# Optimization experiments

Hardware: AMD Instinct MI355X
Metric: run time of the kernel (lower is better)

## Reference

```python
"""Hybrid bidirectional encoder trunk (DEPTH layers), applied with the same weights to two request groups.

Even layers: pre-RMSNorm -> one combined input projection whose columns are split into
  [q | k | v] for 2-D neighbourhood attention (mixer A, QK-norm + learned 2-D relative bias) and
  [x0 | x1 | v] for a bidirectional order-2 Hyena operator (mixer B, width-3 centred short conv,
  implicit long filters, FFT convolution); outputs concatenated -> one output projection -> residual.
Odd layers: pre-RMSNorm -> chunked gMLP spatial gating (mixer C, unmasked 128x128 per head group) -> residual.
Every layer: pre-RMSNorm -> squared-ReLU MLP (4*D_MODEL) -> residual.

Inputs : x_prompt (BATCH, SEQ, D_MODEL), x_sample (DEC_BATCH, DEC_SEQ, D_MODEL), weights.
Outputs: (y_prompt (BATCH, SEQ, D_MODEL), y_sample (DEC_BATCH, DEC_SEQ, D_MODEL)).
"""
import math
import jax, jax.numpy as jnp
from jax import lax

D_MODEL = 2048
BATCH = 8
SEQ = 4096
DEPTH = 4
DEC_BATCH = 2
DEC_SEQ = 4096

GRID_W = 64
WIN_H = 8
WIN_W = 16
DH = 128
H_A = D_MODEL // 256
D_A = H_A * DH
D_B = D_MODEL // 2
EMB = 33
FO = 64
FAST_DECAY = 0.3
SLOW_DECAY = 1.5
DECAY_TARGET = 1e-2
D_C = D_MODEL
G_C = 8
DG_C = D_C // G_C
CHUNK = 128
D_FF = 4 * D_MODEL
N_EVEN = (DEPTH + 1) // 2
N_ODD = DEPTH // 2
D_IN_AB = 3 * D_A + 3 * D_B
D_MIX_AB = D_A + D_B
EPS = 1e-6


def rmsnorm(x, g):
    xf = x.astype(jnp.float32)
    y = xf * lax.rsqrt(jnp.mean(xf * xf, axis=-1, keepdims=True) + EPS) * g.astype(jnp.float32)
    return y.astype(x.dtype)


def neighbourhood_attention(q, k, v, q_gain, k_gain, rpb):
    B, L, H, Dh = q.shape
    rows = L // GRID_W
    kh = min(WIN_H, rows)
    q = (rmsnorm(q, q_gain) * (Dh ** -0.5)).reshape(B, rows, GRID_W, H, Dh)
    k = rmsnorm(k, k_gain).reshape(B, rows, GRID_W, H, Dh)
    v = v.reshape(B, rows, GRID_W, H, Dh)
    col = jnp.arange(GRID_W)
    cs = jnp.clip(col - WIN_W // 2, 0, GRID_W - WIN_W)
    qc, kc = col[:, None], col[None, :]
    col_ok = (kc >= cs[:, None]) & (kc < cs[:, None] + WIN_W)
    dc = jnp.clip(kc - qc, -(WIN_W - 1), WIN_W - 1) + WIN_W - 1
    bias_c = rpb.astype(jnp.float32)[:, :, dc]
    bias_c = jnp.where(col_ok, bias_c, -jnp.inf)

    def row_block(r):
        rs = jnp.clip(r - kh // 2, 0, rows - kh)
        q_r = lax.dynamic_index_in_dim(q, r, axis=1, keepdims=False)
        k_r = lax.dynamic_slice_in_dim(k, rs, kh, axis=1)
        v_r = lax.dynamic_slice_in_dim(v, rs, kh, axis=1)
        dr = rs + jnp.arange(kh) - r + WIN_H - 1
        bias = jnp.take(bias_c, dr, axis=1).transpose(0, 2, 1, 3)
        s = jnp.einsum('bqhd,bikhd->bhqik', q_r, k_r).astype(jnp.float32) + bias
        p = jax.nn.softmax(s.reshape(B, H, GRID_W, kh * GRID_W), axis=-1)
        p = p.reshape(B, H, GRID_W, kh, GRID_W).astype(v.dtype)
        return jnp.einsum('bhqik,bikhd->bqhd', p, v_r)

    o = lax.map(row_block, jnp.arange(rows))
    return o.transpose(1, 0, 2, 3, 4).reshape(B, L, H * Dh)


def short_conv3(z, w, b):
    zp = jnp.pad(z, ((0, 0), (1, 1), (0, 0)))
    return zp[:, :-2] * w[0] + zp[:, 1:-1] * w[1] + zp[:, 2:] * w[2] + b


def hyena_kernel(L, f_w1, f_b1, f_w2, f_b2, f_w3, f_b3, f_wout, f_freq):
    f32 = jnp.float32
    t = jnp.linspace(0.0, 1.0, L, dtype=f32)[:, None]
    bands = (EMB - 1) // 2
    w = 2.0 * math.pi * jnp.arange(L, dtype=f32)[:, None] / L
    f = jnp.linspace(1e-4, bands - 1, bands, dtype=f32)[None, :]
    z = jnp.concatenate([t, jnp.cos(f * w), -jnp.sin(f * w)], axis=-1)
    fr = f_freq.astype(f32)
    h = jnp.sin(fr * (z @ f_w1.astype(f32) + f_b1.astype(f32)))
    h = jnp.sin(fr * (h @ f_w2.astype(f32) + f_b2.astype(f32)))
    h = jnp.sin(fr * (h @ f_w3.astype(f32) + f_b3.astype(f32)))
    h = h @ f_wout.astype(f32)
    deltas = jnp.abs(jnp.linspace(math.log(DECAY_TARGET) / FAST_DECAY,
                                  math.log(DECAY_TARGET) / SLOW_DECAY, D_B, dtype=f32))
    decay = jnp.exp(-t * deltas)
    h_fwd = h[:, :D_B] * decay
    h_bwd = h[:, D_B:] * decay
    kern = jnp.concatenate([h_fwd, jnp.zeros((1, D_B), f32), h_bwd[:0:-1]], axis=0)
    return kern / jnp.sum(jnp.abs(kern), axis=0, keepdims=True)


def hyena(z, kern, h_bias):
    B, L, _ = z.shape
    x0, x1, v = jnp.split(z, 3, axis=-1)
    u = (v * x1).astype(jnp.float32)
    y = jnp.fft.irfft(jnp.fft.rfft(u, n=2 * L, axis=1) * jnp.fft.rfft(kern, axis=0)[None],
                      n=2 * L, axis=1)[:, :L]
    y = y + u * h_bias.astype(jnp.float32)
    return (y * x0.astype(jnp.float32)).astype(z.dtype)


def mixer_ab(h, w_in, sc_w, sc_b, q_gain, k_gain, rpb, f_w1, f_b1, f_w2, f_b2, f_w3, f_b3,
             f_wout, f_freq, h_bias, w_out):
    B, L, _ = h.shape
    p = h @ w_in
    q = p[..., :D_A].reshape(B, L, H_A, DH)
    k = p[..., D_A:2 * D_A].reshape(B, L, H_A, DH)
    v = p[..., 2 * D_A:3 * D_A].reshape(B, L, H_A, DH)
    a = neighbourhood_attention(q, k, v, q_gain, k_gain, rpb)
    z = short_conv3(p[..., 3 * D_A:], sc_w, sc_b)
    kern = hyena_kernel(L, f_w1, f_b1, f_w2, f_b2, f_w3, f_b3, f_wout, f_freq)
    b = hyena(z, kern, h_bias)
    return jnp.concatenate([a, b], axis=-1) @ w_out


def mixer_c(h, w_in, v_gain, w_s, b_s, w_out):
    B, L, _ = h.shape
    zz = jax.nn.gelu(h @ w_in)
    u, v = jnp.split(zz, 2, axis=-1)
    v = rmsnorm(v, v_gain).reshape(B, L // CHUNK, CHUNK, G_C, DG_C)
    s = jnp.einsum('gpq,bnqgc->bnpgc', w_s, v) + b_s.T[None, None, :, :, None]
    return (u * s.reshape(B, L, D_C)) @ w_out


def mlp_sqrelu(h, w1, w2):
    return jnp.square(jax.nn.relu(h @ w1)) @ w2


def trunk(x, norm_mix, norm_mlp, w_in_ab, sc_w, sc_b, q_gain, k_gain, rpb, f_w1, f_b1, f_w2, f_b2,
          f_w3, f_b3, f_wout, f_freq, h_bias, w_out_ab, w_in_c, v_gain, w_s, b_s, w_out_c,
          w_mlp1, w_mlp2):
    for i in range(DEPTH):
        j = i // 2
        h = rmsnorm(x, norm_mix[i])
        if i % 2 == 0:
            x = x + mixer_ab(h, w_in_ab[j], sc_w[j], sc_b[j], q_gain[j], k_gain[j], rpb[j],
                             f_w1[j], f_b1[j], f_w2[j], f_b2[j], f_w3[j], f_b3[j], f_wout[j],
                             f_freq[j], h_bias[j], w_out_ab[j])
        else:
            x = x + mixer_c(h, w_in_c[j], v_gain[j], w_s[j], b_s[j], w_out_c[j])
        x = x + mlp_sqrelu(rmsnorm(x, norm_mlp[i]), w_mlp1[i], w_mlp2[i])
    return x


def setup_inputs(seed: int = 0) -> dict:
    key = jax.random.key(seed)
    ks = iter(jax.random.split(key, 40))

    def nrm(shape, scale):
        return jax.random.normal(next(ks), shape, jnp.float32) * scale

    def gain(shape):
        return 1.0 + nrm(shape, 0.05)

    return {
        "x_prompt": nrm((BATCH, SEQ, D_MODEL), 1.0),
        "x_sample": nrm((DEC_BATCH, DEC_SEQ, D_MODEL), 1.0),
        "norm_mix": gain((DEPTH, D_MODEL)),
        "norm_mlp": gain((DEPTH, D_MODEL)),
        "w_in_ab": nrm((N_EVEN, D_MODEL, D_IN_AB), D_MODEL ** -0.5),
        "sc_w": nrm((N_EVEN, 3, 3 * D_B), 3 ** -0.5),
        "sc_b": nrm((N_EVEN, 3 * D_B), 0.02),
        "q_gain": gain((N_EVEN, DH)),
        "k_gain": gain((N_EVEN, DH)),
        "rpb": nrm((N_EVEN, H_A, 2 * WIN_H - 1, 2 * WIN_W - 1), 0.1),
        "f_w1": nrm((N_EVEN, EMB, FO), EMB ** -0.5),
        "f_b1": nrm((N_EVEN, FO), 0.1),
        "f_w2": nrm((N_EVEN, FO, FO), FO ** -0.5),
        "f_b2": nrm((N_EVEN, FO), 0.1),
        "f_w3": nrm((N_EVEN, FO, FO), FO ** -0.5),
        "f_b3": nrm((N_EVEN, FO), 0.1),
        "f_wout": nrm((N_EVEN, FO, 2 * D_B), FO ** -0.5),
        "f_freq": 1.0 + nrm((N_EVEN, FO), 0.1),
        "h_bias": nrm((N_EVEN, D_B), 0.5),
        "w_out_ab": nrm((N_EVEN, D_MIX_AB, D_MODEL), D_MIX_AB ** -0.5),
        "w_in_c": nrm((N_ODD, D_MODEL, 2 * D_C), D_MODEL ** -0.5),
        "v_gain": gain((N_ODD, D_C)),
        "w_s": nrm((N_ODD, G_C, CHUNK, CHUNK), CHUNK ** -0.5),
        "b_s": 1.0 + nrm((N_ODD, G_C, CHUNK), 0.1),
        "w_out_c": nrm((N_ODD, D_C, D_MODEL), D_C ** -0.5),
        "w_mlp1": nrm((DEPTH, D_MODEL, D_FF), D_MODEL ** -0.5),
        "w_mlp2": nrm((DEPTH, D_FF, D_MODEL), D_FF ** -0.5),
    }


def reference(x_prompt, x_sample, norm_mix, norm_mlp, w_in_ab, sc_w, sc_b, q_gain, k_gain, rpb,
              f_w1, f_b1, f_w2, f_b2, f_w3, f_b3, f_wout, f_freq, h_bias, w_out_ab, w_in_c,
              v_gain, w_s, b_s, w_out_c, w_mlp1, w_mlp2):
    y_prompt = trunk(x_prompt, norm_mix, norm_mlp, w_in_ab, sc_w, sc_b, q_gain, k_gain, rpb,
                     f_w1, f_b1, f_w2, f_b2, f_w3, f_b3, f_wout, f_freq, h_bias, w_out_ab,
                     w_in_c, v_gain, w_s, b_s, w_out_c, w_mlp1, w_mlp2)
    y_sample = trunk(x_sample, norm_mix, norm_mlp, w_in_ab, sc_w, sc_b, q_gain, k_gain, rpb,
                     f_w1, f_b1, f_w2, f_b2, f_w3, f_b3, f_wout, f_freq, h_bias, w_out_ab,
                     w_in_c, v_gain, w_s, b_s, w_out_c, w_mlp1, w_mlp2)
    return (y_prompt, y_sample)
```

## Files before the change

### kernel.hip

```cpp
#include <hip/hip_runtime.h>
#include <cstdio>
#include <cstdint>
#include <cmath>
namespace pg8 {
#define PG8_LAS __attribute__((address_space(3)))
typedef unsigned short bf16_t;
typedef short bf16x8 __attribute__((ext_vector_type(8)));
typedef float f32x4 __attribute__((ext_vector_type(4)));
typedef unsigned u32x4 __attribute__((ext_vector_type(4)));
constexpr int BM = 256, BK = 64, HALF = 128, HTB = HALF * BK * 2  , STAGE_BYTES = 8 * HTB, NXCD = 8, WGM = 8;

__host__ __device__ __forceinline__ int lds_byte(int r, int c) { const int st = (r >> 4) * 2 + (c >> 5), rr = r & 15, cc = c & 31, ob = rr * 64 + cc * 2; return st * 1024 + (ob ^ (((ob >> 9) & 1) << 5)); }
__host__ __device__ __forceinline__ void stage_rc(int b, int& R, int& C) { const int st = b / 1024, sb = b % 1024, swz = sb ^ (((sb >> 9) & 1) << 5); R = (st >> 1) * 16 + swz / 64; C = (st & 1) * 32 + (swz % 64) / 2; }
__host__ __device__ __forceinline__ int perm32(int rho) { const int n = rho >> 4, i = rho & 15; return 8 * (i >> 2) + 4 * n + (i & 3); }

struct Unit { int pm, pn; };
struct Gemm { const bf16_t* A; const bf16_t* Bt; int M, N, K, lda, wbase; };
__device__ __forceinline__ int lane_id_asm() { int l; asm volatile("v_mbcnt_lo_u32_b32 %0, -1, 0\n\tv_mbcnt_hi_u32_b32 %0, -1, %0" : "=v"(l)); return l; }

struct StaticOrder {
    int nM, nN, nwg, G, c;
    __host__ __device__ void init(int M, int N, int G_, int c_) { nM = M / BM; nN = N / BM; nwg = nM * nN; G = G_; c = c_; }
    __host__ __device__ bool next(int i, Unit& u) const {
        const long L = (long)i * G + c; if (L >= nwg) return false;
// ... 375 lines not shown
}

__device__ __forceinline__ void xb_rows(Frame& F) {
    const int gw = F.vcu * NWAVES + F.wave, NGW = F.G * NWAVES;
    for (int m = gw; m < M; m += NGW) {
        const GAS f32x4* xr = (const GAS f32x4*)xrow_ptr(F, 0, m) + F.lane;
        f32x4 v[8]; float s = 0.f;
#pragma unroll
        for (int j = 0; j < 8; ++j) { v[j] = xr[64 * j]; s += (v[j].x * v[j].x + v[j].y * v[j].y) + (v[j].z * v[j].z + v[j].w * v[j].w); }
        s = wave_sum(s);
        GAS unsigned long long* o8 = (GAS unsigned long long*)(F.XB + (size_t)m * DM) + F.lane;
#pragma unroll
        for (int j = 0; j < 8; ++j) o8[64 * j] = (unsigned long long)pk2(v[j].x, v[j].y) | ((unsigned long long)pk2(v[j].z, v[j].w) << 32);
        { const float h0 = bfhi(pk2(0.f, s)), h1 = bfhi(pk2(0.f, s - h0)), h2 = s - h0 - h1;
          if (F.lane < 32) F.SSA[(size_t)m * 32 + F.lane] = (bf16)(pk2(F.lane == 0 ? h0 : (F.lane == 1 ? h1 : (F.lane == 2 ? h2 : 0.f)), 0.f) & 0xffffu); }
    }
}
__device__ __forceinline__ void zero_f32(Frame& F, gf p, int n) {
    for (int i = F.vcu * NTHR + F.tid; i < n / 4; i += F.G * NTHR) ((GAS f32x4*)p)[i] = pg8::zero4();
}
__device__ __forceinline__ void transpose_item(gcf W, gcf gain, int K, int N, gb WT, LAS float* scr, int item, int lane) {
    const int nblk = N / 64, kb = item / nblk, nb = item % nblk, k0 = 64 * kb, n0 = 64 * nb;
    const int lr = lane >> 4, lc = lane & 15;
    f32x4 v[16];
#pragma unroll
    for (int i = 0; i < 16; ++i) v[i] = *(const GAS f32x4*)(W + (size_t)(k0 + 4 * i + lr) * N + n0 + 4 * lc);
    float gk[16];
    if (gain) {
#pragma unroll
        for (int i = 0; i < 16; ++i) gk[i] = gain[k0 + 4 * i + lr];
    } else {
#pragma unroll
        for (int i = 0; i < 16; ++i) gk[i] = 1.0f;
    }
#pragma unroll
    for (int i = 0; i < 16; ++i) asm volatile("" : "+v"(gk[i]));
#pragma unroll
    for (int i = 0; i < 16; ++i) *(LAS f32x4*)(scr + (4 * i + lr) * 68 + 4 * lc) = v[i] * gk[i];
    LDS_WAIT(); asm volatile("" ::: "memory");
    const int kc = lane & 7, nr = lane >> 3;
#pragma unroll
    for (int j = 0; j < 8; ++j) { const int n = 8 * j + nr; const LAS float* s = scr + (8 * kc) * 68 + n;
        v4u o; o.x = pk2(s[0 * 68], s[1 * 68]); o.y = pk2(s[2 * 68], s[3 * 68]); o.z = pk2(s[4 * 68], s[5 * 68]); o.w = pk2(s[6 * 68], s[7 * 68]);
        *(GAS v4u*)(WT + (size_t)(n0 + n) * K + k0 + 8 * kc) = o; }
    LDS_WAIT(); asm volatile("" ::: "memory");
}
struct CvtJob { gcf W; gcf gain; gb T; int K, N; };
template <int NJ> __device__ __forceinline__ void convert_jobs(Frame& F, const CvtJob (&jobs)[NJ], int lds_off) {
    LAS float* scr = (LAS float*)(F.lds + lds_off + F.wave * 17408);
    const int gw = F.vcu * NWAVES + F.wave, NGW = F.G * NWAVES;
    int total = 0;
#pragma unroll
    for (int q = 0; q < NJ; ++q) total += (jobs[q].K / 64) * (jobs[q].N / 64);
    for (int it = gw; it < total; it += NGW) {
        int r = it;
#pragma unroll
        for (int q = 0; q < NJ; ++q) { const int I = (jobs[q].K / 64) * (jobs[q].N / 64);
            if (r >= 0 && r < I) transpose_item(jobs[q].W, jobs[q].gain, jobs[q].K, jobs[q].N, jobs[q].T, scr, r, F.lane);
            r -= I; }
    }
}

template <class P> __device__ __forceinline__ P unif_ptr(P p) { const unsigned long long v = (unsigned long long)p;
    const unsigned lo = __builtin_amdgcn_readfirstlane((unsigned)v), hi = __builtin_amdgcn_readfirstlane((unsigned)(v >> 32)); return (P)(((unsigned long long)hi << 32) | lo); }
__device__ __forceinline__ void filter_gen(Frame& F, gcf fw1v, gcf fb1v, gcf fw2v, gcf fb2v, gcf fw3v, gcf fb3v,
                                           gcf fwoutv, gcf ffreqv) {
    gcf fw1 = unif_ptr(fw1v), fb1 = unif_ptr(fb1v), fw2 = unif_ptr(fw2v), fb2 = unif_ptr(fb2v), fw3 = unif_ptr(fw3v), fb3 = unif_ptr(fb3v), fwout = unif_ptr(fwoutv), ffreq = unif_ptr(ffreqv);
    LAS float* zf = (LAS float*)(F.lds);
    LAS float* ha = zf + 16 * 36;
    LAS float* hb = ha + 16 * 64;
    for (int unit = F.bx; unit < SEQL / 16; unit += F.G) {
        const int t0 = unit * 16;
        __syncthreads();
        for (int e = F.tid; e < 16 * EMB; e += NTHR) {
            const int tl = e / EMB, k = e % EMB, t = t0 + tl;
            const float tlin = (float)t / (float)(SEQL - 1);
            const float w = 6.283185307179586f * (float)t / (float)SEQL;
            float z;
            if (k == 0) z = tlin;
            else { const int kk = (k - 1) & 15; const float fk = 1e-4f + (float)kk * ((15.0f - 1e-4f) / 15.0f); z = (k <= 16) ? cosf(fk * w) : -sinf(fk * w); }
            zf[tl * 36 + k] = z;
        }
        __syncthreads();
        for (int e = F.tid; e < 16 * FO; e += NTHR) {
            const int tl = e / FO, o = e % FO; float s = fb1[o];
            static_assert(EMB % 11 == 0 && FO % 16 == 0, "filter MLP load batches");
            for (int k0 = 0; k0 < EMB; k0 += 11) { float wv[11];
#pragma unroll
                for (int j = 0; j < 11; ++j) wv[j] = fw1[(k0 + j) * FO + o];
#pragma unroll
                for (int j = 0; j < 11; ++j) asm volatile("" : "+v"(wv[j]));
#pragma unroll
                for (int j = 0; j < 11; ++j) s += zf[tl * 36 + k0 + j] * wv[j]; }
            ha[tl * FO + o] = sinf(ffreq[o] * s);
        }
        __syncthreads();
        for (int e = F.tid; e < 16 * FO; e += NTHR) {
            const int tl = e / FO, o = e % FO; float s = fb2[o];
            for (int k0 = 0; k0 < FO; k0 += 16) { float wv[16];
#pragma unroll
                for (int j = 0; j < 16; ++j) wv[j] = fw2[(k0 + j) * FO + o];
#pragma unroll
                for (int j = 0; j < 16; ++j) asm volatile("" : "+v"(wv[j]));
#pragma unroll
                for (int j = 0; j < 16; ++j) s += ha[tl * FO + k0 + j] * wv[j]; }
            hb[tl * FO + o] = sinf(ffreq[o] * s);
        }
        __syncthreads();
        for (int e = F.tid; e < 16 * FO; e += NTHR) {
            const int tl = e / FO, o = e % FO; float s = fb3[o];
            for (int k0 = 0; k0 < FO; k0 += 16) { float wv[16];
#pragma unroll
                for (int j = 0; j < 16; ++j) wv[j] = fw3[(k0 + j) * FO + o];
#pragma unroll
                for (int j = 0; j < 16; ++j) asm volatile("" : "+v"(wv[j]));
#pragma unroll
                for (int j = 0; j < 16; ++j) s += hb[tl * FO + k0 + j] * wv[j]; }
            ha[o * 16 + tl] = sinf(ffreq[o] * s);
        }
        __syncthreads();
        for (int q = 0; q < 4; ++q) {
            const int o = F.tid + NTHR * q;
            float acc[16];
#pragma unroll
            for (int i = 0; i < 16; ++i) acc[i] = 0.f;
            for (int k0 = 0; k0 < FO; k0 += 16) { float wq[16];
#pragma unroll
              for (int j = 0; j < 16; ++j) wq[j] = fwout[(k0 + j) * (2 * DB) + o];
#pragma unroll
              for (int j = 0; j < 16; ++j) asm volatile("" : "+v"(wq[j]));
#pragma unroll
              for (int j = 0; j < 16; ++j) { const int k = k0 + j; const float wv = wq[j];
                const f32x4 h0 = *(const LAS f32x4*)(ha + k * 16), h1 = *(const LAS f32x4*)(ha + k * 16 + 4), h2 = *(const LAS f32x4*)(ha + k * 16 + 8), h3 = *(const LAS f32x4*)(ha + k * 16 + 12);
                acc[0] += h0[0] * wv; acc[1] += h0[1] * wv; acc[2] += h0[2] * wv; acc[3] += h0[3] * wv; acc[4] += h1[0] * wv; acc[5] += h1[1] * wv; acc[6] += h1[2] * wv; acc[7] += h1[3] * wv;
                acc[8] += h2[0] * wv; acc[9] += h2[1] * wv; acc[10] += h2[2] * wv; acc[11] += h2[3] * wv; acc[12] += h3[0] * wv; acc[13] += h3[1] * wv; acc[14] += h3[2] * wv; acc[15] += h3[3] * wv; } }
            const int c = o & (DB - 1);
            const float dlo = -15.350567286626973f, dhi = -3.0701134573253945f;
            const float delta = fabsf(dlo + (float)c * ((dhi - dlo) / (float)(DB - 1)));
            gf frow = F.FILT + (size_t)c * KLEN;
            gb rrow = F.RVF + (size_t)c * RVF_PITCH;
#pragma unroll
            for (int i = 0; i < 16; ++i) { const int t = t0 + i; const float tlin = (float)t / (float)(SEQL - 1); const float v = acc[i] * expf(-tlin * delta);
                if (o < DB) { frow[t] = v; rrow[SEQL - t] = (bf16)f2bf(v); } else if (t > 0) { frow[KLEN - t] = v; rrow[SEQL + t] = (bf16)f2bf(v); } else { frow[SEQL] = 0.f; rrow[0] = 0; } }
            if (unit == 0 && o < DB) {
#pragma unroll
                for (int i = 0; i < 32; ++i) rrow[KLEN + i] = 0;
            }
        }
    }
}

struct PrepRegs { v4u x[3][3]; };
__device__ __forceinline__ void prep_load(PrepRegs& R, gcb PB, int cb, int bt, int tl, int cv) {
    const int b = bt >> 6, tb = bt & 63, t = tb * 64 + tl, c = cb * 64 + 8 * cv;
    gcb p = PB + ((size_t)b * SEQL + t) * DHALF + c;
#pragma unroll
    for (int part = 0; part < 3; ++part) {
        R.x[part][0] = (t > 0) ? *(const GAS v4u*)(p + part * DB - DHALF) : (v4u){0u, 0u, 0u, 0u};
        R.x[part][1] = *(const GAS v4u*)(p + part * DB);
        R.x[part][2] = (t < SEQL - 1) ? *(const GAS v4u*)(p + part * DB + DHALF) : (v4u){0u, 0u, 0u, 0u};
    }
}
struct PrepW { f32x4 w[3][2]; f32x4 b[2]; };
__device__ __forceinline__ void prep_weights(PrepW& W, gcf scw, gcf scb, int col) {
#pragma unroll
    for (int k = 0; k < 3; ++k) { W.w[k][0] = *(const GAS f32x4*)(scw + k * DHALF + col); W.w[k][1] = *(const GAS f32x4*)(scw + k * DHALF + col + 4); }
    W.b[0] = *(const GAS f32x4*)(scb + col); W.b[1] = *(const GAS f32x4*)(scb + col + 4);
}
__device__ __forceinline__ void conv8(float (&z)[8], const v4u (&x)[3], const PrepW& W) {
#pragma unroll
    for (int e = 0; e < 8; ++e) z[e] = (e < 4) ? W.b[0][e] : W.b[1][e - 4];
#pragma unroll
    for (int k = 0; k < 3; ++k) { const v4u v = x[k];
        z[0] += bflo(v.x) * W.w[k][0][0]; z[1] += bfhi(v.x) * W.w[k][0][1]; z[2] += bflo(v.y) * W.w[k][0][2]; z[3] += bfhi(v.y) * W.w[k][0][3];
        z[4] += bflo(v.z) * W.w[k][1][0]; z[5] += bfhi(v.z) * W.w[k][1][1]; z[6] += bflo(v.w) * W.w[k][1][2]; z[7] += bfhi(v.w) * W.w[k][1][3]; }
}
__device__ __forceinline__ void hyena_prep(Frame& F, gcb PB, gb UT, gb X0T, gcf scw, gcf scb) {
    LAS bf16* tu = (LAS bf16*)(F.lds);
    LAS bf16* tx = tu + 64 * 72;
    const int tl = F.tid >> 3, cv = F.tid & 7;
    const int NBT = NSEQ * 64, nb = F.G >> 4, cb = F.bx & 15;
    if ((F.G & 15) != 0 || nb == 0) return;
    PrepW W0, W1, W2;
    prep_weights(W0, scw, scb, cb * 64 + 8 * cv); prep_weights(W1, scw, scb, DB + cb * 64 + 8 * cv); prep_weights(W2, scw, scb, 2 * DB + cb * 64 + 8 * cv);
    int bt = F.bx >> 4;
    PrepRegs R;
    if (bt < NBT) prep_load(R, PB, cb, bt, tl, cv);
    for (; bt < NBT; bt += nb) {
        float z0[8], z1[8], z2[8];
        conv8(z0, R.x[0], W0); conv8(z1, R.x[1], W1); conv8(z2, R.x[2], W2);
        if (bt + nb < NBT) prep_load(R, PB, cb, bt + nb, tl, cv);
        __syncthreads();
#pragma unroll
        for (int e = 0; e < 8; ++e) { tu[(8 * cv + e) * 72 + tl] = (bf16)f2bf(z2[e] * z1[e]); tx[(8 * cv + e) * 72 + tl] = (bf16)f2bf(z0[e]); }
        __syncthreads();
        const int cl = F.tid >> 3, tc = F.tid & 7, b = bt >> 6, tb = bt & 63;
        const size_t o = ((size_t)(cb * 64 + cl) * NSEQ + b) * SEQL + tb * 64 + 8 * tc;
        *(GAS v4u*)(UT + o) = *(const LAS v4u*)(tu + cl * 72 + 8 * tc);
        *(GAS v4u*)(X0T + o) = *(const LAS v4u*)(tx + cl * 72 + 8 * tc);
    }
}
__device__ __forceinline__ void filter_norm(Frame& F) {
    const int gw = F.vcu * NWAVES + F.wave, NGW = F.G * NWAVES;
    for (int c = gw; c < DB; c += NGW) {
        const GAS f32x4* p = (const GAS f32x4*)(F.FILT + (size_t)c * KLEN) + F.lane; float s = 0.f;
        for (int j0 = 0; j0 < KLEN / 256; j0 += 16) { f32x4 v[16];
#pragma unroll
            for (int j = 0; j < 16; ++j) v[j] = p[64 * (j0 + j)];
#pragma unroll
            for (int j = 0; j < 16; ++j) asm volatile("" : "+v"(v[j]));
#pragma unroll
            for (int j = 0; j < 16; ++j) s += (fabsf(v[j].x) + fabsf(v[j].y)) + (fabsf(v[j].z) + fabsf(v[j].w)); }
        s = wave_sum(s);
        if (F.lane == 0) F.INVS[c] = 1.f / s;
    }
}
constexpr int HY_C_OFF = 92416;
constexpr int HY_CS = 8704;
constexpr int HY_Z_OFF = HY_C_OFF + 8 * HY_CS;
static_assert(HY_Z_OFF + 128 <= MISC_OFF, "hyena LDS map");
typedef short bf16x8_t __attribute__((ext_vector_type(8)));
template <bool PRE>
__device__ __forceinline__ void hyena_build_copies(Frame& F, gcb rv, int zmin, int nz, v4u A0 = (v4u){0u, 0u, 0u, 0u}, v4u B0 = (v4u){0u, 0u, 0u, 0u}) {
    for (int zi = F.tid; zi < nz; zi += NTHR) {
        gcb p = rv + SEQL + zmin + 8 * zi;
        v4u A, B;
        if (PRE && zi < NTHR) { A = A0; B = B0; } else { A = *(const GAS v4u*)p; B = *(const GAS v4u*)(p + 8); }
        const unsigned d[8] = {A.x, A.y, A.z, A.w, B.x, B.y, B.z, B.w};
#pragma unroll
// ... 164 lines not shown
        *(GAS v4u*)(O + ((size_t)b * SEQL + tb * 64 + tl) * ldo + cb * 64 + 8 * cc) = *(const LAS v4u*)(tl_ + tl * 72 + 8 * cc);
    }
}
typedef short s16x4_t __attribute__((ext_vector_type(4)));
template <int NCH> __device__ __forceinline__ unsigned img_off(unsigned row, unsigned ch) { return (128u * NCH) * (row >> 3) + 512u * (ch >> 2) + 64u * (row & 7) + 16u * ((ch & 3) ^ ((row >> 2) & 3)); }
__device__ __forceinline__ s16x4_t ds_tr(const LAS unsigned char* p) { return __builtin_bit_cast(s16x4_t, __builtin_amdgcn_ds_read_tr16_b64_v4i16((LAS s16x4_t*)p)); }
__device__ __forceinline__ float sumsq8(v4u v) {
    const float a0 = bflo(v.x), a1 = bfhi(v.x), a2 = bflo(v.y), a3 = bfhi(v.y), a4 = bflo(v.z), a5 = bfhi(v.z), a6 = bflo(v.w), a7 = bfhi(v.w);
    return ((a0 * a0 + a1 * a1) + (a2 * a2 + a3 * a3)) + ((a4 * a4 + a5 * a5) + (a6 * a6 + a7 * a7));
}
constexpr int AT_RING = 0, AT_RKT = 9 * 16384, AT_RPB = AT_RKT + 2 * 2304, AT_GN = AT_RPB + 2 * 1920;
static_assert(AT_GN + 512 <= MISC_OFF, "attention LDS map");
#define AT_WAIT(n) asm volatile("s_waitcnt vmcnt(" #n ")" ::: "memory")
#define AT_BAR() do { asm volatile("s_waitcnt lgkmcnt(0)" ::: "memory"); __builtin_amdgcn_s_barrier(); asm volatile("" ::: "memory"); } while (0)
struct AtUnit { int b, h, r0, rs0; };
__device__ __forceinline__ AtUnit at_unit(int wu) { AtUnit u; u.b = wu >> 8; u.h = (wu >> 5) & 7; u.r0 = 2 * (wu & 31); u.rs0 = min(max(u.r0 - 4, 0), 56); return u; }
__device__ __forceinline__ void attn_coop(Frame& F, gcb PAv, gb O0v, int ldo, gcf qgv, gcf kgv, gcf rpbv, gcf RKPv) {
    const int w = F.wave;
    gcb PA_ = unif_ptr(PAv); gb O0_ = unif_ptr(O0v); gcf qg_ = unif_ptr(qgv), kg_ = unif_ptr(kgv), rpb_ = unif_ptr(rpbv), RKP_ = unif_ptr(RKPv);
    asm volatile("" : "+s"(PA_), "+s"(O0_), "+s"(qg_), "+s"(kg_), "+s"(rpb_), "+s"(RKP_));
    const int per = (NSEQ * HA * 32 + F.G - 1) / F.G, NUN = NSEQ * HA * 32;
#define AT_WU(k) ((F.G == 256) ? (F.vcu >> 5) * (32 * per) + 32 * (k) + (F.vcu & 31) : F.vcu * per + (k))
#define AT_OFFS(ln_) unsigned offK[2], offV[2]; \
    _Pragma("unroll") for (int i = 0; i < 2; ++i) { const int q = 2 * w + i; \
        const int rho = 4 * q + ((ln_) >> 4), ch = ((ln_) & 15) ^ (rho & 15); \
        const int rg = q >> 1, c4 = 2 * (q & 1) + ((ln_) >> 5), r7 = ((ln_) & 31) >> 2, row = 8 * rg + r7, chv = 4 * c4 + (((ln_) & 3) ^ ((row >> 2) & 3)); \
        offK[i] = (unsigned)(rho * DHALF + DA + 8 * ch); offV[i] = (unsigned)(row * DHALF + 2 * DA + 8 * chv); }
#define AT_BASE(U) (PA + ((size_t)(U).b * SEQL + (U).rs0 * 64) * DHALF + (U).h * DH)
#define AT_ISSUE(base, off, rs0_, j) do { const int jj_ = min((j), 63 - (rs0_)); _Pragma("unroll") for (int i = 0; i < 2; ++i) \
            __builtin_amdgcn_global_load_lds((const GAS unsigned*)((base) + (size_t)jj_ * 64 * DHALF + off[i]), (LAS unsigned*)(F.lds + AT_RING + (j) * 16384 + 1024 * (2 * w + i)), 16, 0, 0); } while (0)
    if (AT_WU(0) >= NUN) return;
    { gcb PA = PA_; const AtUnit u0 = at_unit(AT_WU(0)); gcb b0 = AT_BASE(u0); const int l0_ = pg8::lane_id_asm(); AT_OFFS(l0_); (void)offV;
      __syncthreads();
      if (F.tid < DH) ((LAS float*)(F.lds + AT_GN))[F.tid] = qg_[F.tid] * kg_[F.tid];
      __syncthreads();
#pragma unroll
      for (int j = 0; j < 9; ++j) AT_ISSUE(b0, offK, u0.rs0, j); }
    for (int k = 0; k < per; ++k) {
        const int wu = AT_WU(k);
        if (wu >= NUN) break;
        const bool has_next = (k + 1 < per) && (AT_WU(k + 1) < NUN);
        const int lane = pg8::lane_id_asm();
        gcb PA = PA_; gb O_ = O0_; gcf qg = qg_, kg = kg_, rpb = rpb_, RKP = RKP_;
        asm volatile("" : "+s"(PA), "+s"(O_), "+s"(qg), "+s"(kg), "+s"(rpb), "+s"(RKP));
        const int m = lane & 15, g = lane >> 4, lq = m >> 2, lp = lane & 3;
        AT_OFFS(lane);
        const AtUnit U = at_unit(wu);
        const int b = U.b, h = U.h, r0 = U.r0, rs0 = U.rs0, r = r0 + (w >> 2), c0 = 16 * (w & 3);
        const int rs = min(max(r - 4, 0), 56), kc0 = min(max(c0 - 8, 0), 32), ro = rs - rs0;
        const size_t tokb = (size_t)b * SEQL;
        gcb baseU = AT_BASE(U);
        LAS float* rkt = (LAS float*)(F.lds + AT_RKT) + (k & 1) * 576;
        for (int e = 64 * w + lane; e < 576; e += NTHR) { const int krow = min(rs0 + (e >> 6), 63);
            const f32x4 p4 = *(const GAS f32x4*)(RKP + (tokb + krow * 64 + (e & 63)) * 32 + h * 4);
            rkt[e] = rsqrtf(((p4.x + p4.y) + (p4.z + p4.w)) * (1.f / DH) + EPS); }
        const LAS float* rkw = rkt + ro * 64 + kc0 + 4 * g;
        LAS float* rpt = (LAS float*)(F.lds + AT_RPB) + (k & 1) * 480;
        { const int e = 64 * w + lane; if (e < 465) rpt[e] = rpb[h * 465 + e]; }
        bf16x8_t Qf[4];
        {
            gcb qp = PA + (tokb + r * 64 + c0 + m) * DHALF + h * DH + 8 * g;
            v4u qr[4]; float ss = 0.f;
#pragma unroll
            for (int ks = 0; ks < 4; ++ks) { qr[ks] = *(const GAS v4u*)(qp + 32 * ks); ss += sumsq8(qr[ks]); }
            ss = pg8::sum_rows4(ss);
            const float rq = rsqrtf(ss * (1.f / DH) + EPS) * 0.08838834764831845f;
#pragma unroll
            for (int ks = 0; ks < 4; ++ks) {
                const f32x4 ga = *(const LAS f32x4*)(F.lds + AT_GN + 4 * (32 * ks + 8 * g)), gb_ = *(const LAS f32x4*)(F.lds + AT_GN + 4 * (32 * ks + 8 * g + 4));
                const v4u v = qr[ks]; v4u o;
                o.x = pk2(bflo(v.x) * rq * ga.x, bfhi(v.x) * rq * ga.y); o.y = pk2(bflo(v.y) * rq * ga.z, bfhi(v.y) * rq * ga.w);
                o.z = pk2(bflo(v.z) * rq * gb_.x, bfhi(v.z) * rq * gb_.y); o.w = pk2(bflo(v.w) * rq * gb_.z, bfhi(v.w) * rq * gb_.w);
                Qf[ks] = __builtin_bit_cast(bf16x8_t, o);
            }
        }
        f32x4 S[16];
#define AT_KSTEP(j, i) do { const LAS unsigned char* kb_ = F.lds + AT_RING + (j) * 16384; bf16x8_t kf_[2][4]; \
            _Pragma("unroll") for (int hf = 0; hf < 2; ++hf) { const int rho = kc0 + 16 * hf + m; \
                _Pragma("unroll") for (int ks = 0; ks < 4; ++ks) kf_[hf][ks] = *(const LAS bf16x8_t*)(kb_ + 256 * rho + 16 * ((4 * ks + g) ^ (rho & 15))); } \
            __builtin_amdgcn_sched_barrier(0);                                \
            _Pragma("unroll") for (int hf = 0; hf < 2; ++hf) { f32x4 a = pg8::zero4(); \
                _Pragma("unroll") for (int ks = 0; ks < 4; ++ks) a = __builtin_amdgcn_mfma_f32_16x16x32_bf16(kf_[hf][ks], Qf[ks], a, 0, 0, 0); \
                S[2 * (i) + hf] = a; } } while (0)
#define AT_KROW(j) do { if (ro == 0) { if ((j) < 8) AT_KSTEP(j, ((j) < 8 ? (j) : 0)); } else { if ((j) >= 1) AT_KSTEP(j, ((j) >= 1 ? (j) - 1 : 0)); } } while (0)
#define AT_KPAIR(p, n) do { AT_WAIT(n); AT_BAR(); if ((p) >= 1) { AT_ISSUE(baseU, offV, rs0, 2 * (p) - 2); AT_ISSUE(baseU, offV, rs0, 2 * (p) - 1); } \
            AT_KROW(2 * (p)); if (2 * (p) + 1 <= 8) AT_KROW((2 * (p) + 1 <= 8 ? 2 * (p) + 1 : 8)); } while (0)
        AT_KPAIR(0, 14); AT_KPAIR(1, 10); AT_KPAIR(2, 10); AT_KPAIR(3, 10); AT_KPAIR(4, 12);
#undef AT_KSTEP
#undef AT_KROW
#undef AT_KPAIR
        const int qc = c0 + m, cs = min(max(qc - 8, 0), 48);
        float mx = -3.0e38f;
#pragma unroll
        for (int half = 0; half < 8; ++half) {
            float bv[2][4];
#pragma unroll
            for (int t8 = 0; t8 < 2; ++t8) { const int T = 2 * half + t8; const int dr = rs + (T >> 1) - r + 7; const LAS float* bp = rpt + dr * 31 + 15 - qc;
#pragma unroll
                for (int rr = 0; rr < 4; ++rr) { const int kcol = kc0 + 16 * (T & 1) + 4 * g + rr; const bool ok = (kcol >= cs) && (kcol < cs + 16); bv[t8][rr] = bp[ok ? kcol : qc]; } }
#pragma unroll
            for (int t8 = 0; t8 < 2; ++t8) asm volatile("" : "+v"(bv[t8][0]), "+v"(bv[t8][1]), "+v"(bv[t8][2]), "+v"(bv[t8][3]));
#pragma unroll
            for (int t8 = 0; t8 < 2; ++t8) { const int T = 2 * half + t8;
                const f32x4 rk4 = *(const LAS f32x4*)(rkw + 64 * (T >> 1) + 16 * (T & 1));
#pragma unroll
                for (int rr = 0; rr < 4; ++rr) {
                    const int kcol = kc0 + 16 * (T & 1) + 4 * g + rr;
                    const bool ok = (kcol >= cs) && (kcol < cs + 16);
                    const float sv = ok ? S[T][rr] * rk4[rr] + bv[t8][rr] : -3.0e38f;
                    S[T][rr] = sv; mx = fmaxf(mx, sv);
                } }
        }
        mx = pg8::max_rows4(mx);
        float sum = 0.f;
#pragma unroll
        for (int T = 0; T < 16; ++T)
#pragma unroll
            for (int rr = 0; rr < 4; ++rr) { const float p = (S[T][rr] > -1.0e38f) ? __expf(S[T][rr] - mx) : 0.f; S[T][rr] = p; sum += p; }
        sum = pg8::sum_rows4(sum);
        const float inv = 1.f / sum;
        bf16x8_t Pf[8];
#pragma unroll
        for (int i = 0; i < 8; ++i) { v4u o; o.x = pk2(S[2 * i][0], S[2 * i][1]); o.y = pk2(S[2 * i][2], S[2 * i][3]); o.z = pk2(S[2 * i + 1][0], S[2 * i + 1][1]); o.w = pk2(S[2 * i + 1][2], S[2 * i + 1][3]);
            Pf[i] = __builtin_bit_cast(bf16x8_t, o); }
        const unsigned ldsb = (unsigned)(uintptr_t)F.lds, vE = img_off<16>(kc0 + 4 * g + lq, (lp >> 1)) + 8 * (lp & 1), vO = vE ^ 32u;
        AtUnit Un = U; if (has_next) Un = at_unit(AT_WU(k + 1));
        gcb baseN = AT_BASE(Un);
        f32x4 O[8];
#pragma unroll
        for (int dt = 0; dt < 8; ++dt) O[dt] = pg8::zero4();
#define AT_TR(dst, addr, off) asm volatile("ds_read_b64_tr_b16 %0, %1 offset:%2" : "=v"(dst) : "v"(addr), "n"(off))
#define AT_VSTEP(j, i) do { const unsigned aE_ = ldsb + vE + (unsigned)(AT_RING + (j) * 16384), aO_ = ldsb + vO + (unsigned)(AT_RING + (j) * 16384); s16x4_t tq_[16]; \
            AT_TR(tq_[0], aE_, 0); AT_TR(tq_[1], aE_, 4096); AT_TR(tq_[2], aO_, 0); AT_TR(tq_[3], aO_, 4096); \
            AT_TR(tq_[4], aE_, 512); AT_TR(tq_[5], aE_, 4608); AT_TR(tq_[6], aO_, 512); AT_TR(tq_[7], aO_, 4608); \
            AT_TR(tq_[8], aE_, 1024); AT_TR(tq_[9], aE_, 5120); AT_TR(tq_[10], aO_, 1024); AT_TR(tq_[11], aO_, 5120); \
            AT_TR(tq_[12], aE_, 1536); AT_TR(tq_[13], aE_, 5632); AT_TR(tq_[14], aO_, 1536); AT_TR(tq_[15], aO_, 5632); \
            asm volatile("s_waitcnt lgkmcnt(0)" : "+v"(tq_[0]), "+v"(tq_[1]), "+v"(tq_[2]), "+v"(tq_[3]), "+v"(tq_[4]), "+v"(tq_[5]), "+v"(tq_[6]), "+v"(tq_[7]), \
                         "+v"(tq_[8]), "+v"(tq_[9]), "+v"(tq_[10]), "+v"(tq_[11]), "+v"(tq_[12]), "+v"(tq_[13]), "+v"(tq_[14]), "+v"(tq_[15])); \
            _Pragma("unroll") for (int dt = 0; dt < 8; ++dt) { \
                const bf16x8_t Vf = __builtin_shufflevector(tq_[2 * dt], tq_[2 * dt + 1], 0, 1, 2, 3, 4, 5, 6, 7); \
                O[dt] = __builtin_amdgcn_mfma_f32_16x16x32_bf16(Vf, Pf[i], O[dt], 0, 0, 0); } } while (0)
#define AT_VCOMP(j) do { if (ro == 0) { if ((j) < 8) AT_VSTEP(j, ((j) < 8 ? (j) : 0)); } else { if ((j) >= 1) AT_VSTEP(j, ((j) >= 1 ? (j) - 1 : 0)); } } while (0)
        if (has_next) {
#define AT_VPAIR(p, n) do { AT_WAIT(n); AT_BAR(); if ((p) == 0) AT_ISSUE(baseU, offV, rs0, 8); else { AT_ISSUE(baseN, offK, Un.rs0, 2 * (p) - 2); AT_ISSUE(baseN, offK, Un.rs0, 2 * (p) - 1); } \
                AT_VCOMP(2 * (p)); if (2 * (p) + 1 <= 8) AT_VCOMP((2 * (p) + 1 <= 8 ? 2 * (p) + 1 : 8)); } while (0)
            AT_VPAIR(0, 12); AT_VPAIR(1, 10); AT_VPAIR(2, 10); AT_VPAIR(3, 10); AT_VPAIR(4, 12);
#undef AT_VPAIR
        } else {
#define AT_VPAIR(p, n) do { AT_WAIT(n); AT_BAR(); if ((p) == 0) AT_ISSUE(baseU, offV, rs0, 8); \
                AT_VCOMP(2 * (p)); if (2 * (p) + 1 <= 8) AT_VCOMP((2 * (p) + 1 <= 8 ? 2 * (p) + 1 : 8)); } while (0)
            AT_VPAIR(0, 12); AT_VPAIR(1, 10); AT_VPAIR(2, 6); AT_VPAIR(3, 2); AT_VPAIR(4, 0);
#undef AT_VPAIR
        }
#undef AT_VSTEP
#undef AT_TR
#undef AT_VCOMP
        gb op = O_ + (tokb + r * 64 + c0 + m) * ldo + h * DH + 4 * g;
#pragma unroll
        for (int dt = 0; dt < 8; ++dt) { const f32x4 o = O[dt] * inv; *(GAS v2u*)(op + 16 * dt) = (v2u){pk2(o.x, o.y), pk2(o.z, o.w)}; }
        if (has_next) {
            AT_BAR();
            AT_ISSUE(baseN, offK, Un.rs0, 8);
        }
    }
#undef AT_ISSUE
#undef AT_OFFS
#undef AT_BASE
#undef AT_WU
}
#undef AT_WAIT
#undef AT_BAR
constexpr int GM_W_OFF = 65536, GM_WRS = 288;
struct GateRegs { v4u v[8]; f32x4 p0, p1; };
__device__ __forceinline__ void gate_load(GateRegs& R, gcb ZZ, gcf RVS, int unit, int tid) {
    const int n = unit >> 3, gch = unit & 7, tok0 = n * 128;
#pragma unroll
    for (int x = 0; x < 8; ++x) { const int e = tid + NTHR * x, row = e >> 5, ch = e & 31; R.v[x] = *(const GAS v4u*)(ZZ + (size_t)(tok0 + row) * DC2 + DM + gch * 256 + 8 * ch); }
    gcf pp = RVS + (size_t)(tok0 + (tid >> 2)) * 32 + 8 * (tid & 3);
    R.p0 = *(const GAS f32x4*)pp; R.p1 = *(const GAS f32x4*)(pp + 4);
}
__device__ __forceinline__ void gate_rv(const GateRegs& R, LAS float* rvl, int tid) {
    float sacc = ((R.p0[0] + R.p0[1]) + (R.p0[2] + R.p0[3])) + ((R.p1[0] + R.p1[1]) + (R.p1[2] + R.p1[3]));
    sacc += swz_xor<1>(sacc); sacc += swz_xor<2>(sacc);
    if ((tid & 3) == 0) rvl[tid >> 2] = rsqrtf(sacc * (1.f / DM) + EPS);
}
__device__ __forceinline__ unsigned scale2(unsigned w, float r) { return pk2(bflo(w) * r, bfhi(w) * r); }
__device__ __forceinline__ void gmlp_gate_mfma(Frame& F, gb ZZ, gcf vgain, gcf ws_, gcf bs_) {
    const int w = F.wave;
    LAS float* rvl = (LAS float*)(F.lds + GM_W_OFF + 128 * GM_WRS);
    const int NU = (M / 128) * 8;
    if ((F.G & 7) != 0) return;
    const int gch = F.bx & 7;
    int unit = F.bx;
    GateRegs R;
    if (unit < NU) gate_load(R, ZZ, F.RVS, unit, F.tid);
    __syncthreads();
    for (int e = F.tid; e < 128 * 16; e += NTHR) { const int p = e >> 4, q8 = e & 15; gcf wp = ws_ + (size_t)gch * 16384 + p * 128 + 8 * q8;
        const f32x4 a = *(const GAS f32x4*)wp, bq = *(const GAS f32x4*)(wp + 4);
        *(LAS v4u*)(F.lds + GM_W_OFF + p * GM_WRS + 16 * q8) = (v4u){pk2(a.x, a.y), pk2(a.z, a.w), pk2(bq.x, bq.y), pk2(bq.z, bq.w)}; }
    if (unit < NU) gate_rv(R, rvl, F.tid);
    int par = 0;
    for (; unit < NU; unit += F.G, par ^= 1) {
        const int tok0 = (unit >> 3) * 128;
        int lane_ = F.lane; asm volatile("" : "+v"(lane_));
        const int m = lane_ & 15, g4 = lane_ >> 4, lq = m >> 2, lp = lane_ & 3;
        __syncthreads();
#pragma unroll
        for (int x = 0; x < 8; ++x) { const int e = F.tid + NTHR * x; const float r = rvl[par * 128 + (e >> 5)]; const v4u v = R.v[x];
            *(LAS v4u*)(F.lds + img_off<32>(e >> 5, e & 31)) = (v4u){scale2(v.x, r), scale2(v.y, r), scale2(v.z, r), scale2(v.w, r)}; }
        if (unit + F.G < NU) gate_load(R, ZZ, F.RVS, unit + F.G, F.tid);
        __syncthreads();
        f32x4 acc[8][2];
#pragma unroll
        for (int mt = 0; mt < 8; ++mt) { acc[mt][0] = pg8::zero4(); acc[mt][1] = pg8::zero4(); }
#pragma unroll
        for (int ks = 0; ks < 4; ++ks) {
            bf16x8_t Vf[2];
#pragma unroll
            for (int jj = 0; jj < 2; ++jj) { const int ct = 2 * w + jj;
                const s16x4_t t0 = ds_tr(F.lds + img_off<32>(32 * ks + 8 * g4 + lq, 2 * ct + (lp >> 1)) + 8 * (lp & 1));
                const s16x4_t t1 = ds_tr(F.lds + img_off<32>(32 * ks + 8 * g4 + 4 + lq, 2 * ct + (lp >> 1)) + 8 * (lp & 1));
                Vf[jj] = __builtin_shufflevector(t0, t1, 0, 1, 2, 3, 4, 5, 6, 7); }
#pragma unroll
            for (int mt = 0; mt < 8; ++mt) { const bf16x8_t Wf = *(const LAS bf16x8_t*)(F.lds + GM_W_OFF + (16 * mt + m) * GM_WRS + 64 * ks + 16 * g4);
                acc[mt][0] = __builtin_amdgcn_mfma_f32_16x16x32_bf16(Vf[0], Wf, acc[mt][0], 0, 0, 0);
                acc[mt][1] = __builtin_amdgcn_mfma_f32_16x16x32_bf16(Vf[1], Wf, acc[mt][1], 0, 0, 0); }
        }
        if (unit + F.G < NU) gate_rv(R, rvl + (par ^ 1) * 128, F.tid);
        const int colb = gch * 256 + 32 * w + 4 * g4;
        const f32x4 gn0 = *(const GAS f32x4*)(vgain + colb), gn1 = *(const GAS f32x4*)(vgain + colb + 16);
        gb ub = ZZ + (size_t)(tok0 + m) * DC2 + colb;
        float bsq[8]; v2u uq[8][2];
#pragma unroll
        for (int mt = 0; mt < 8; ++mt) { bsq[mt] = bs_[gch * 128 + 16 * mt + m];
#pragma unroll
// ... 165 lines not shown
```

Measured before the change: 14.83 ms.

## Pipeline neighbourhood-attention K/V loads per row, vectorise filter stores, double filter-MLP work per thread

The neighbourhood-attention loop now waits and synchronises once per K/V row instead of once per pair of rows. Each step refills a single ring slot, which gives finer-grained overlap between the ring loads and the MFMA work at the cost of more barriers. The implicit-filter MLP maps each thread to one output and two token rows, reusing each loaded weight twice. The filter writes to FILT and RVF become vector stores in place of scalar per-element stores, aiming to cut memory transactions. The rewritten reverse-index store logic, with its t0==0 edge case, could introduce correctness bugs.

```diff
diff --git a/kernel.hip b/kernel.hip
--- a/kernel.hip
+++ b/kernel.hip
@@ -481,45 +481,42 @@
             zf[tl * 36 + k] = z;
         }
         __syncthreads();
-        for (int e = F.tid; e < 16 * FO; e += NTHR) {
-            const int tl = e / FO, o = e % FO; float s = fb1[o];
-            static_assert(EMB % 11 == 0 && FO % 16 == 0, "filter MLP load batches");
+        static_assert(EMB % 11 == 0 && FO % 16 == 0 && NTHR == 8 * FO, "filter MLP load batches / thread map");
+#define FG_MAP int ts_ = F.tid; asm volatile("" : "+v"(ts_)); const int o_ = ts_ & (FO - 1), tl0 = ts_ >> 6
+        { FG_MAP; float s0 = fb1[o_], s1 = s0;
             for (int k0 = 0; k0 < EMB; k0 += 11) { float wv[11];
 #pragma unroll
-                for (int j = 0; j < 11; ++j) wv[j] = fw1[(k0 + j) * FO + o];
+                for (int j = 0; j < 11; ++j) wv[j] = fw1[(k0 + j) * FO + o_];
 #pragma unroll
                 for (int j = 0; j < 11; ++j) asm volatile("" : "+v"(wv[j]));
 #pragma unroll
-                for (int j = 0; j < 11; ++j) s += zf[tl * 36 + k0 + j] * wv[j]; }
-            ha[tl * FO + o] = sinf(ffreq[o] * s);
-        }
-        __syncthreads();
-        for (int e = F.tid; e < 16 * FO; e += NTHR) {
-            const int tl = e / FO, o = e % FO; float s = fb2[o];
+                for (int j = 0; j < 11; ++j) { s0 += zf[tl0 * 36 + k0 + j] * wv[j]; s1 += zf[(tl0 + 8) * 36 + k0 + j] * wv[j]; } }
+            const float fq_ = ffreq[o_]; ha[tl0 * FO + o_] = sinf(fq_ * s0); ha[(tl0 + 8) * FO + o_] = sinf(fq_ * s1); }
+        __syncthreads();
+        { FG_MAP; float s0 = fb2[o_], s1 = s0;
             for (int k0 = 0; k0 < FO; k0 += 16) { float wv[16];
 #pragma unroll
-                for (int j = 0; j < 16; ++j) wv[j] = fw2[(k0 + j) * FO + o];
+                for (int j = 0; j < 16; ++j) wv[j] = fw2[(k0 + j) * FO + o_];
 #pragma unroll
                 for (int j = 0; j < 16; ++j) asm volatile("" : "+v"(wv[j]));
 #pragma unroll
-                for (int j = 0; j < 16; ++j) s += ha[tl * FO + k0 + j] * wv[j]; }
-            hb[tl * FO + o] = sinf(ffreq[o] * s);
-        }
-        __syncthreads();
-        for (int e = F.tid; e < 16 * FO; e += NTHR) {
-            const int tl = e / FO, o = e % FO; float s = fb3[o];
+                for (int j = 0; j < 16; ++j) { s0 += ha[tl0 * FO + k0 + j] * wv[j]; s1 += ha[(tl0 + 8) * FO + k0 + j] * wv[j]; } }
+            const float fq_ = ffreq[o_]; hb[tl0 * FO + o_] = sinf(fq_ * s0); hb[(tl0 + 8) * FO + o_] = sinf(fq_ * s1); }
+        __syncthreads();
+        { FG_MAP; float s0 = fb3[o_], s1 = s0;
             for (int k0 = 0; k0 < FO; k0 += 16) { float wv[16];
 #pragma unroll
-                for (int j = 0; j < 16; ++j) wv[j] = fw3[(k0 + j) * FO + o];
+                for (int j = 0; j < 16; ++j) wv[j] = fw3[(k0 + j) * FO + o_];
 #pragma unroll
                 for (int j = 0; j < 16; ++j) asm volatile("" : "+v"(wv[j]));
 #pragma unroll
-                for (int j = 0; j < 16; ++j) s += hb[tl * FO + k0 + j] * wv[j]; }
-            ha[o * 16 + tl] = sinf(ffreq[o] * s);
-        }
-        __syncthreads();
+                for (int j = 0; j < 16; ++j) { s0 += hb[tl0 * FO + k0 + j] * wv[j]; s1 += hb[(tl0 + 8) * FO + k0 + j] * wv[j]; } }
+            const float fq_ = ffreq[o_]; ha[o_ * 16 + tl0] = sinf(fq_ * s0); ha[o_ * 16 + tl0 + 8] = sinf(fq_ * s1); }
+        __syncthreads();
+#undef FG_MAP
         for (int q = 0; q < 4; ++q) {
-            const int o = F.tid + NTHR * q;
+            int tq_ = F.tid; asm volatile("" : "+v"(tq_));
+            const int o = tq_ + NTHR * q;
             float acc[16];
 #pragma unroll
             for (int i = 0; i < 16; ++i) acc[i] = 0.f;
@@ -538,12 +535,35 @@
             const float delta = fabsf(dlo + (float)c * ((dhi - dlo) / (float)(DB - 1)));
             gf frow = F.FILT + (size_t)c * KLEN;
             gb rrow = F.RVF + (size_t)c * RVF_PITCH;
-#pragma unroll
-            for (int i = 0; i < 16; ++i) { const int t = t0 + i; const float tlin = (float)t / (float)(SEQL - 1); const float v = acc[i] * expf(-tlin * delta);
-                if (o < DB) { frow[t] = v; rrow[SEQL - t] = (bf16)f2bf(v); } else if (t > 0) { frow[KLEN - t] = v; rrow[SEQL + t] = (bf16)f2bf(v); } else { frow[SEQL] = 0.f; rrow[0] = 0; } }
+            float v[16];
+#pragma unroll
+            for (int i = 0; i < 16; ++i) { const int t = t0 + i; const float tlin = (float)t / (float)(SEQL - 1); v[i] = acc[i] * expf(-tlin * delta); }
+            if (o < DB) {
+#pragma unroll
+                for (int i4 = 0; i4 < 4; ++i4) *(GAS f32x4*)(frow + t0 + 4 * i4) = (f32x4){v[4 * i4], v[4 * i4 + 1], v[4 * i4 + 2], v[4 * i4 + 3]};
+                gb rs_ = rrow + (SEQL - t0);
+                rs_[0] = (bf16)f2bf(v[0]);
+                *(GAS v4u*)(rs_ - 8) = (v4u){pk2(v[8], v[7]), pk2(v[6], v[5]), pk2(v[4], v[3]), pk2(v[2], v[1])};
+                *(GAS v2u*)(rs_ - 12) = (v2u){pk2(v[12], v[11]), pk2(v[10], v[9])};
+                *(GAS unsigned*)(rs_ - 14) = pk2(v[14], v[13]);
+                rs_[-15] = (bf16)f2bf(v[15]);
+            } else {
+                gf fs_ = frow + (KLEN - t0);
+                *(GAS f32x4*)(fs_ - 4) = (f32x4){v[4], v[3], v[2], v[1]};
+                *(GAS f32x4*)(fs_ - 8) = (f32x4){v[8], v[7], v[6], v[5]};
+                *(GAS f32x4*)(fs_ - 12) = (f32x4){v[12], v[11], v[10], v[9]};
+                *(GAS v2u*)(fs_ - 14) = (v2u){__builtin_bit_cast(unsigned, v[14]), __builtin_bit_cast(unsigned, v[13])};
+                fs_[-15] = v[15];
+                gb rs_ = rrow + (SEQL + t0);
+                *(GAS v4u*)(rs_ + 8) = (v4u){pk2(v[8], v[9]), pk2(v[10], v[11]), pk2(v[12], v[13]), pk2(v[14], v[15])};
+                if (t0 > 0) { fs_[0] = v[0]; *(GAS v4u*)rs_ = (v4u){pk2(v[0], v[1]), pk2(v[2], v[3]), pk2(v[4], v[5]), pk2(v[6], v[7])}; }
+                else { frow[SEQL] = 0.f; rrow[0] = 0;
+#pragma unroll
+                    for (int i = 1; i < 8; ++i) rs_[i] = (bf16)f2bf(v[i]); }
+            }
             if (unit == 0 && o < DB) {
 #pragma unroll
-                for (int i = 0; i < 32; ++i) rrow[KLEN + i] = 0;
+                for (int i4 = 0; i4 < 4; ++i4) *(GAS v4u*)(rrow + KLEN + 8 * i4) = (v4u){0u, 0u, 0u, 0u};
             }
         }
     }
@@ -874,13 +894,11 @@
             _Pragma("unroll") for (int hf = 0; hf < 2; ++hf) { f32x4 a = pg8::zero4(); \
                 _Pragma("unroll") for (int ks = 0; ks < 4; ++ks) a = __builtin_amdgcn_mfma_f32_16x16x32_bf16(kf_[hf][ks], Qf[ks], a, 0, 0, 0); \
                 S[2 * (i) + hf] = a; } } while (0)
-#define AT_KROW(j) do { if (ro == 0) { if ((j) < 8) AT_KSTEP(j, ((j) < 8 ? (j) : 0)); } else { if ((j) >= 1) AT_KSTEP(j, ((j) >= 1 ? (j) - 1 : 0)); } } while (0)
-#define AT_KPAIR(p, n) do { AT_WAIT(n); AT_BAR(); if ((p) >= 1) { AT_ISSUE(baseU, offV, rs0, 2 * (p) - 2); AT_ISSUE(baseU, offV, rs0, 2 * (p) - 1); } \
-            AT_KROW(2 * (p)); if (2 * (p) + 1 <= 8) AT_KROW((2 * (p) + 1 <= 8 ? 2 * (p) + 1 : 8)); } while (0)
-        AT_KPAIR(0, 14); AT_KPAIR(1, 10); AT_KPAIR(2, 10); AT_KPAIR(3, 10); AT_KPAIR(4, 12);
+#define AT_KITER(j) do { AT_WAIT(14); AT_BAR(); if ((j) >= 1) AT_ISSUE(baseU, offV, rs0, (j) - 1); \
+            if (ro == 0) { if ((j) < 8) AT_KSTEP(j, ((j) < 8 ? (j) : 0)); } else { if ((j) >= 1) AT_KSTEP(j, ((j) >= 1 ? (j) - 1 : 0)); } } while (0)
+        AT_KITER(0); AT_KITER(1); AT_KITER(2); AT_KITER(3); AT_KITER(4); AT_KITER(5); AT_KITER(6); AT_KITER(7); AT_KITER(8);
 #undef AT_KSTEP
-#undef AT_KROW
-#undef AT_KPAIR
+#undef AT_KITER
         const int qc = c0 + m, cs = min(max(qc - 8, 0), 48);
         float mx = -3.0e38f;
 #pragma unroll
@@ -934,15 +952,13 @@
                 O[dt] = __builtin_amdgcn_mfma_f32_16x16x32_bf16(Vf, Pf[i], O[dt], 0, 0, 0); } } while (0)
 #define AT_VCOMP(j) do { if (ro == 0) { if ((j) < 8) AT_VSTEP(j, ((j) < 8 ? (j) : 0)); } else { if ((j) >= 1) AT_VSTEP(j, ((j) >= 1 ? (j) - 1 : 0)); } } while (0)
         if (has_next) {
-#define AT_VPAIR(p, n) do { AT_WAIT(n); AT_BAR(); if ((p) == 0) AT_ISSUE(baseU, offV, rs0, 8); else { AT_ISSUE(baseN, offK, Un.rs0, 2 * (p) - 2); AT_ISSUE(baseN, offK, Un.rs0, 2 * (p) - 1); } \
-                AT_VCOMP(2 * (p)); if (2 * (p) + 1 <= 8) AT_VCOMP((2 * (p) + 1 <= 8 ? 2 * (p) + 1 : 8)); } while (0)
-            AT_VPAIR(0, 12); AT_VPAIR(1, 10); AT_VPAIR(2, 10); AT_VPAIR(3, 10); AT_VPAIR(4, 12);
-#undef AT_VPAIR
+#define AT_VITER(j) do { AT_WAIT(14); AT_BAR(); if ((j) == 0) AT_ISSUE(baseU, offV, rs0, 8); else AT_ISSUE(baseN, offK, Un.rs0, (j) - 1); AT_VCOMP(j); } while (0)
+            AT_VITER(0); AT_VITER(1); AT_VITER(2); AT_VITER(3); AT_VITER(4); AT_VITER(5); AT_VITER(6); AT_VITER(7); AT_VITER(8);
+#undef AT_VITER
         } else {
-#define AT_VPAIR(p, n) do { AT_WAIT(n); AT_BAR(); if ((p) == 0) AT_ISSUE(baseU, offV, rs0, 8); \
-                AT_VCOMP(2 * (p)); if (2 * (p) + 1 <= 8) AT_VCOMP((2 * (p) + 1 <= 8 ? 2 * (p) + 1 : 8)); } while (0)
-            AT_VPAIR(0, 12); AT_VPAIR(1, 10); AT_VPAIR(2, 6); AT_VPAIR(3, 2); AT_VPAIR(4, 0);
-#undef AT_VPAIR
+#define AT_VITER(j, n) do { AT_WAIT(n); AT_BAR(); if ((j) == 0) AT_ISSUE(baseU, offV, rs0, 8); AT_VCOMP(j); } while (0)
+            AT_VITER(0, 14); AT_VITER(1, 14); AT_VITER(2, 12); AT_VITER(3, 10); AT_VITER(4, 8); AT_VITER(5, 6); AT_VITER(6, 4); AT_VITER(7, 2); AT_VITER(8, 0);
+#undef AT_VITER
         }
 #undef AT_VSTEP
 #undef AT_TR
```

Result: no change. 14.72 ms (-0.7%).
